# Kernel tuning notes

Hardware: AMD Instinct MI355X
Metric: run time of the kernel (lower is better)

## Reference

```python
"""Hybrid decoder layer (Hymba-style parallel head groups) over all positions at once.

Each layer:
  u = RMSNorm(h)
  one combined input projection of u -> columns partitioned into
    mLSTM group (4 heads): q, k (short causal conv + SiLU), v, output gate o, input gate i, forget gate f
    dilated sliding-window attention group (8 heads): q, k, v (QK-norm + rotary)
  mLSTM: chunkwise-parallel matrix memory with exponential input gate, sigmoid forget gate, max stabiliser
  attention: every head evaluates the three causal dilated patterns (128,1),(512,4),(2048,16);
             the three outputs are combined per position weighted by their softmax denominators
  concat(mLSTM heads, attention heads) -> one output projection -> residual
  u2 = RMSNorm(h); SwiGLU FFN -> residual

Inputs: x (BATCH, SEQ, D_MODEL) float32 plus per-layer parameters stacked over DEPTH.
Output: (BATCH, SEQ, D_MODEL).
"""
import jax
import jax.numpy as jnp
from jax import lax
import numpy as np

D_MODEL = 2048
BATCH = 2
SEQ = 4096
DEPTH = 1

M_HEADS = 4
A_HEADS = 8
M_V_DIM = D_MODEL // 2 // M_HEADS
M_QK_DIM = M_V_DIM // 2
A_HEAD_DIM = D_MODEL // 2 // A_HEADS
M_CHUNK = 64
CONV_WIDTH = 4
GATE_CAP = 15.0
ATTN_PATTERNS = ((128, 1), (512, 4), (2048, 16))
ROPE_THETA = 10000.0
NORM_EPS = 1e-6
D_FF = ((8 * D_MODEL + 3 * 256 - 1) // (3 * 256)) * 256
M_QK_WIDTH = M_HEADS * M_QK_DIM
M_V_WIDTH = M_HEADS * M_V_DIM
A_WIDTH = A_HEADS * A_HEAD_DIM
MIX_WIDTH = M_V_WIDTH + A_WIDTH
SPLIT_SIZES = (M_QK_WIDTH, M_QK_WIDTH, M_V_WIDTH, M_V_WIDTH, M_HEADS, M_HEADS, A_WIDTH, A_WIDTH, A_WIDTH)
IN_WIDTH = 2 * M_QK_WIDTH + 2 * M_V_WIDTH + 2 * M_HEADS + 3 * A_WIDTH


def rms_norm(x, w):
    xf = x.astype(jnp.float32)
    y = xf * lax.rsqrt(jnp.mean(xf * xf, axis=-1, keepdims=True) + NORM_EPS)
    return y * w.astype(jnp.float32)


def to_heads(t, n_heads):
    b, s, _ = t.shape
    return t.reshape(b, s, n_heads, -1).transpose(0, 2, 1, 3)


def from_heads(t):
    b, h, s, d = t.shape
    return t.transpose(0, 2, 1, 3).reshape(b, s, h * d)


def soft_cap(z):
    return GATE_CAP * jnp.tanh(z / GATE_CAP)


def causal_short_conv(x, w, b):
    k_width = w.shape[0]
    s = x.shape[1]
    xp = jnp.pad(x, ((0, 0), (k_width - 1, 0), (0, 0)))
    y = b
    for j in range(k_width):
        y = y + w[j] * xp[:, j:j + s]
    return y


def rope_tables(s, dim):
    inv_freq = ROPE_THETA ** (-jnp.arange(0, dim, 2, dtype=jnp.float32) / dim)
    ang = jnp.arange(s, dtype=jnp.float32)[:, None] * inv_freq[None, :]
    return jnp.cos(ang), jnp.sin(ang)


def apply_rope(x, cos, sin):
    half = x.shape[-1] // 2
    x1, x2 = x[..., :half], x[..., half:]
    return jnp.concatenate([x1 * cos - x2 * sin, x2 * cos + x1 * sin], axis=-1)


def mlstm_chunkwise(q, k, v, i_pre, f_pre):
    """q,k (B,H,S,Dk), v (B,H,S,Dv), i_pre/f_pre (B,H,S) -> h (B,H,S,Dv), all float32."""
    b, h, s, dk = q.shape
    dv = v.shape[-1]
    L = M_CHUNK
    nc = s // L
    q = q.reshape(b, h, nc, L, dk) * (dk ** -0.5)
    k = k.reshape(b, h, nc, L, dk)
    v = v.reshape(b, h, nc, L, dv)
    log_i = i_pre.reshape(b, h, nc, L)
    log_f = jax.nn.log_sigmoid(f_pre).reshape(b, h, nc, L)
    cum_f = jnp.cumsum(log_f, axis=-1)
    g = cum_f[..., -1]
    a = g[..., None] - cum_f + log_i
    m_loc = jnp.max(a, axis=-1)
    w_state = jnp.exp(a - m_loc[..., None])
    kv_c = jnp.einsum('bhcl,bhcld,bhcle->bhcde', w_state, k, v)
    n_c = jnp.einsum('bhcl,bhcld->bhcd', w_state, k)

    def step(carry, inp):
        c_st, n_st, m_st = carry
        kv, nn, ml, gg = inp
        m_new = jnp.maximum(gg + m_st, ml)
        s_old = jnp.exp(gg + m_st - m_new)
        s_new = jnp.exp(ml - m_new)
        c_new = s_old[..., None, None] * c_st + s_new[..., None, None] * kv
        n_new = s_old[..., None] * n_st + s_new[..., None] * nn
        return (c_new, n_new, m_new), (c_st, n_st, m_st)

    init = (jnp.zeros((b, h, dk, dv), jnp.float32), jnp.zeros((b, h, dk), jnp.float32),
            jnp.zeros((b, h), jnp.float32))
    xs = (jnp.moveaxis(kv_c, 2, 0), jnp.moveaxis(n_c, 2, 0), jnp.moveaxis(m_loc, 2, 0), jnp.moveaxis(g, 2, 0))
    _, (c_prev, n_prev, m_prev) = lax.scan(step, init, xs)
    c_prev = jnp.moveaxis(c_prev, 0, 2)
    n_prev = jnp.moveaxis(n_prev, 0, 2)
    m_prev = jnp.moveaxis(m_prev, 0, 2)

    causal = jnp.tril(jnp.ones((L, L), dtype=bool))
    d_log = cum_f[..., :, None] - cum_f[..., None, :] + log_i[..., None, :]
    d_log = jnp.where(causal, d_log, -jnp.inf)
    inter_log = cum_f + m_prev[..., None]
    m_t = jnp.maximum(inter_log, jnp.max(d_log, axis=-1))
    p_intra = jnp.exp(d_log - m_t[..., None])
    w_inter = jnp.exp(inter_log - m_t)
    s_qk = jnp.einsum('bhctd,bhcsd->bhcts', q, k) * p_intra
    num = (w_inter[..., None] * jnp.einsum('bhctd,bhcde->bhcte', q, c_prev)
           + jnp.einsum('bhcts,bhcse->bhcte', s_qk, v))
    den = w_inter * jnp.einsum('bhctd,bhcd->bhct', q, n_prev) + jnp.sum(s_qk, axis=-1)
    out = num / jnp.maximum(jnp.abs(den), jnp.exp(-m_t))[..., None]
    return out.reshape(b, h, s, dv)


def dilated_window_attention(q, k, v, window, dilation):
    """Causal: query t attends to t, t-d, ..., t-window. q,k,v (B,H,S,Dh) float32.
    Returns output (B,H,S,Dh) and log softmax denominator (B,H,S)."""
    b, h, s, dh = q.shape
    w_sub = window // dilation
    L = s // dilation
    nb = -(-L // w_sub)
    lp = nb * w_sub

    def to_sub(t):
        t = t.reshape(b, h, L, dilation, dh).transpose(0, 1, 3, 2, 4)
        return jnp.pad(t, ((0, 0), (0, 0), (0, 0), (0, lp - L), (0, 0)))

    def band(t):
        t = jnp.pad(t, ((0, 0), (0, 0), (0, 0), (w_sub, 0), (0, 0))).reshape(b, h, dilation, nb + 1, w_sub, dh)
        return jnp.concatenate([t[:, :, :, :-1], t[:, :, :, 1:]], axis=4)

    qb = to_sub(q).reshape(b, h, dilation, nb, w_sub, dh)
    kb = band(to_sub(k))
    vb = band(to_sub(v))
    scores = jnp.einsum('bhrnqd,bhrnkd->bhrnqk', qb, kb) * (dh ** -0.5)
    qi = jnp.arange(w_sub)[:, None]
    kj = jnp.arange(2 * w_sub)[None, :]
    blk = jnp.arange(nb)[:, None, None]
    dist = qi + w_sub - kj
    valid = (dist >= 0) & (dist <= w_sub) & (blk * w_sub + kj - w_sub >= 0)
    scores = jnp.where(valid, scores, -jnp.inf)
    m = jnp.max(scores, axis=-1, keepdims=True)
    p = jnp.exp(scores - m)
    den = jnp.sum(p, axis=-1)
    o = jnp.einsum('bhrnqk,bhrnkd->bhrnqd', p, vb) / den[..., None]
    lse = m[..., 0] + jnp.log(den)
    o = o.reshape(b, h, dilation, lp, dh)[:, :, :, :L].transpose(0, 1, 3, 2, 4).reshape(b, h, s, dh)
    lse = lse.reshape(b, h, dilation, lp)[:, :, :, :L].transpose(0, 1, 3, 2).reshape(b, h, s)
    return o, lse


def setup_inputs(seed: int = 0) -> dict:
    key = jax.random.key(seed)
    ks = jax.random.split(key, 20)
    f32 = jnp.float32

    def nrm(k, shape, scale):
        return jax.random.normal(k, shape, f32) * scale

    return {
        "x": nrm(ks[0], (BATCH, SEQ, D_MODEL), 1.0),
        "norm1_w": 1.0 + nrm(ks[1], (DEPTH, D_MODEL), 0.02),
        "w_in": nrm(ks[2], (DEPTH, D_MODEL, IN_WIDTH), D_MODEL ** -0.5),
        "conv_w": nrm(ks[3], (DEPTH, CONV_WIDTH, 2 * M_QK_WIDTH), CONV_WIDTH ** -0.5),
        "conv_b": nrm(ks[4], (DEPTH, 2 * M_QK_WIDTH), 0.01),
        "igate_b": nrm(ks[5], (DEPTH, M_HEADS), 0.1),
        "fgate_b": jnp.linspace(3.0, 6.0, M_HEADS, dtype=f32) + nrm(ks[6], (DEPTH, M_HEADS), 0.1),
        "q_norm_w": 1.0 + nrm(ks[7], (DEPTH, A_HEAD_DIM), 0.02),
        "k_norm_w": 1.0 + nrm(ks[8], (DEPTH, A_HEAD_DIM), 0.02),
        "mlstm_norm_w": 1.0 + nrm(ks[9], (DEPTH, M_HEADS, M_V_DIM), 0.02),
        "attn_norm_w": 1.0 + nrm(ks[10], (DEPTH, A_HEADS, A_HEAD_DIM), 0.02),
        "w_out": nrm(ks[11], (DEPTH, MIX_WIDTH, D_MODEL), MIX_WIDTH ** -0.5),
        "norm2_w": 1.0 + nrm(ks[12], (DEPTH, D_MODEL), 0.02),
        "w_gate": nrm(ks[13], (DEPTH, D_MODEL, D_FF), D_MODEL ** -0.5),
        "w_up": nrm(ks[14], (DEPTH, D_MODEL, D_FF), D_MODEL ** -0.5),
        "w_down": nrm(ks[15], (DEPTH, D_FF, D_MODEL), D_FF ** -0.5),
    }


def reference(x, norm1_w, w_in, conv_w, conv_b, igate_b, fgate_b, q_norm_w, k_norm_w,
              mlstm_norm_w, attn_norm_w, w_out, norm2_w, w_gate, w_up, w_down):
    dtype = x.dtype
    s = x.shape[1]
    cos, sin = rope_tables(s, A_HEAD_DIM)
    split_points = np.cumsum(SPLIT_SIZES)[:-1].tolist()
    h = x
    for l in range(DEPTH):
        u = rms_norm(h, norm1_w[l]).astype(dtype)
        proj = jnp.matmul(u, w_in[l]).astype(jnp.float32)
        mq, mk, mv, mo, mi, mf, aq, ak, av = jnp.split(proj, split_points, axis=-1)

        qk = jax.nn.silu(causal_short_conv(jnp.concatenate([mq, mk], axis=-1),
                                           conv_w[l].astype(jnp.float32), conv_b[l].astype(jnp.float32)))
        mq, mk = qk[..., :M_QK_WIDTH], qk[..., M_QK_WIDTH:]
        i_pre = soft_cap(mi + igate_b[l].astype(jnp.float32)).transpose(0, 2, 1)
        f_pre = soft_cap(mf + fgate_b[l].astype(jnp.float32)).transpose(0, 2, 1)
        hm = mlstm_chunkwise(to_heads(mq, M_HEADS), to_heads(mk, M_HEADS), to_heads(mv, M_HEADS), i_pre, f_pre)
        hm = rms_norm(hm, mlstm_norm_w[l][:, None, :])
        hm = from_heads(hm) * jax.nn.sigmoid(mo)

        qa = apply_rope(rms_norm(to_heads(aq, A_HEADS), q_norm_w[l]), cos, sin)
        ka = apply_rope(rms_norm(to_heads(ak, A_HEADS), k_norm_w[l]), cos, sin)
        va = to_heads(av, A_HEADS)
        outs = []
        lses = []
        for window, dilation in ATTN_PATTERNS:
            o_p, lse_p = dilated_window_attention(qa, ka, va, window, dilation)
            outs.append(o_p)
            lses.append(lse_p)
        alpha = jax.nn.softmax(jnp.stack(lses, axis=0), axis=0)
        ha = jnp.einsum('pbhs,pbhsd->bhsd', alpha, jnp.stack(outs, axis=0))
        ha = from_heads(rms_norm(ha, attn_norm_w[l][:, None, :]))

        mix = jnp.concatenate([hm, ha], axis=-1).astype(dtype)
        h = h + jnp.matmul(mix, w_out[l])

        u2 = rms_norm(h, norm2_w[l]).astype(dtype)
        ff = jax.nn.silu(jnp.matmul(u2, w_gate[l])) * jnp.matmul(u2, w_up[l])
        h = h + jnp.matmul(ff, w_down[l])
    return h.astype(dtype)
```

## Files before the change

kernel.hip:

```cpp
#include <hip/hip_runtime.h>
#include <cstdio>
#include <cstdint>

#define LAS __attribute__((address_space(3)))
#define GAS __attribute__((address_space(1)))
typedef unsigned short bf16;
typedef short bf16x8 __attribute__((ext_vector_type(8)));
typedef short s16x4 __attribute__((ext_vector_type(4)));
typedef float f32x4 __attribute__((ext_vector_type(4)));
typedef float f32x2 __attribute__((ext_vector_type(2)));
typedef unsigned u32x4 __attribute__((ext_vector_type(4)));
typedef unsigned u32x2 __attribute__((ext_vector_type(2)));
typedef __bf16 bf16x2_t __attribute__((ext_vector_type(2)));

constexpr int BATCH = 2, SEQ = 4096, DM = 2048, MTOK = BATCH * SEQ;
constexpr int INW = 6152, NPROJ = 6144, DFF = 5632, NGU = 2 * DFF;
constexpr int PC_MQ = 0, PC_MK = 512, PC_MO = 1024, PC_MV = 2048, PC_AQ = 3072, PC_AK = 4096, PC_AV = 5120;
constexpr float NORM_EPS = 1e-6f;
constexpr int NWAVES = 8;

constexpr size_t MiB = 1u << 20;
constexpr size_t WS_CTL = 0, CTL_ZERO_BYTES = 32 * 1024;
constexpr size_t WS_GLI = 1 * MiB;
constexpr size_t WS_GLF = WS_GLI + 128 * 1024;
// ... 531 lines not shown
        const size_t trow = (size_t)(b * SEQ + tq[gi]);
        if (!FINAL) {
            bf16* pp = po0 + trow * 1024 + h * 128 + g * 8;
#pragma unroll
            for (int np = 0; np < 4; ++np) { const f32x4 va = o[gi][2 * np] * inv, vb = o[gi][2 * np + 1] * inv; u32x4 ww; ww.x = cvtpk(va[0], va[1]); ww.y = cvtpk(va[2], va[3]); ww.z = cvtpk(vb[0], vb[1]); ww.w = cvtpk(vb[2], vb[3]);
                if (!dry) *(u32x4*)(pp + 32 * np) = ww; }
            if (g == 0 && !dry) pl0[trow * 8 + h] = lse2;
        } else {
            bf16* qrow = proj + trow * NPROJ + PC_AQ + h * 128;
            float ss = 0.f;
#pragma unroll
            for (int nf = 0; nf < 8; ++nf) { const f32x4 v = o[gi][nf] * inv; o[gi][nf] = v; ss += (v[0] * v[0] + v[1] * v[1]) + (v[2] * v[2] + v[3] * v[3]); }
            ss = xg_sum(ss);
            const float rn = __builtin_amdgcn_rsqf(ss * (1.0f / 128.0f) + NORM_EPS);
#pragma unroll
            for (int nf = 0; nf < 8; ++nf) { const int e = 16 * nf + 4 * g; const f32x4 w = *(const f32x4*)(anw + h * 128 + e); const f32x4 v = o[gi][nf] * rn * w;
                u32x2 ww; ww.x = cvtpk(v[0], v[1]); ww.y = cvtpk(v[2], v[3]); if (!dry) *(u32x2*)(qrow + e) = ww; }
        }
    }
}

#ifndef PROBE_PHASE
#define PROBE_PHASE -1
#endif
#define REP_BEGIN(k) for (int rep_ = (PROBE_PHASE == (k)) ? 0 : 1; rep_ < 2; ++rep_) { const bool dry = (rep_ == 0) && (a.dry != 0); (void)dry; \
    int tid = threadIdx.x; asm volatile("" : "+v"(tid)); const int lane = tid & 63, wave = __builtin_amdgcn_readfirstlane(tid >> 6); \
    const int gw = vcu * NWAVES + wave, gt = vcu * (NWAVES * 64) + tid; (void)lane; (void)wave; (void)gw; (void)gt;
#define REP_END }

__global__ void __launch_bounds__(NWAVES * 64, 2) hymba_fwd(Args a) {
    extern __shared__ __attribute__((aligned(16))) unsigned char lds_raw[];
    LAS unsigned char* lds = (LAS unsigned char*)lds_raw;
    volatile LAS unsigned* MISC = (volatile LAS unsigned*)(lds + MISC_OFF);
    const int tid = threadIdx.x, lane = tid & 63, wave = __builtin_amdgcn_readfirstlane(tid >> 6);
    const int G = gridDim.x; const int bx = blockIdx.x; const int vcu = (G % 8 == 0) ? (bx % 8) * (G / 8) + bx / 8 : bx;
    unsigned char* ws = a.ws;
    unsigned* ctl = (unsigned*)(ws + WS_CTL);
    float* gli = (float*)(ws + WS_GLI); float* glf = (float*)(ws + WS_GLF); float* sumsq = (float*)(ws + WS_SUMSQ);
    float* msc_g = (float*)(ws + WS_MSC); float* msc_ml = msc_g + 512; float* msc_mp = msc_g + 1024;
    float* ncb = (float*)(ws + WS_NC);
    float* rcos = (float*)(ws + WS_COS); float* rsin = (float*)(ws + WS_SIN);
    bf16* WinT = (bf16*)(ws + WS_WIN); bf16* kvT = (bf16*)(ws + WS_KV); bf16* Ub = (bf16*)(ws + WS_U); bf16* H1b = (bf16*)(ws + WS_U);
    bf16* proj = (bf16*)(ws + WS_PROJ); bf16* FF = (bf16*)(ws + WS_PROJ);
    bf16* op0 = (bf16*)(ws + WS_OP0); bf16* op1 = (bf16*)(ws + WS_OP1); float* pl0 = (float*)(ws + WS_PL0); float* pl1 = (float*)(ws + WS_PL1);
    bf16* WoutT = (bf16*)(ws + WS_WOUT); bf16* WguT = (bf16*)(ws + WS_WGU); bf16* WdnT = (bf16*)(ws + WS_WDN);

    for (int u = tid; u < (LDS_BYTES - MISC_OFF) / 4; u += NWAVES * 64) ((LAS unsigned*)(lds + MISC_OFF))[u] = 0u;
    __syncthreads();
    XcdBarrier bar = xcd_barrier_post(ctl + CW_BAR, MISC + 8);
    const int NGW = G * NWAVES, NGT = G * NWAVES * 64;

    REP_BEGIN(0)
        for (int i = gt; i < MTOK; i += NGT) sumsq[i] = 0.f;
        for (int i = gt; i < SEQ * 64; i += NGT) {
            const int pos = i >> 6, fi = i & 63;
            const float invf = (float)exp2(-(double)fi * (13.287712379549449 / 64.0));
            const float ang = (float)pos * invf;
            const double rev = (double)ang * 0.15915494309189535; const double fr_ = rev - rint(rev);
            const float ar = (float)(fr_ * 6.283185307179586);
            rcos[i] = cosf(ar); rsin[i] = sinf(ar);
        }
        {
            LAS float* scr = (LAS float*)(lds + wave * 16384);
            constexpr int I_IN = (DM / 64) * (NPROJ / 32), I_OUT = (DM / 64) * (DM / 32), I_GU = (DM / 64) * (NGU / 32), I_DN = (DFF / 64) * (DM / 32);
            constexpr int NITEMS = I_IN + I_OUT + I_GU;
            auto decode = [&](int it) -> TItem {
                TItem t; int r = it;
                if (r < I_IN) { const int nblk = NPROJ / 32, kb = r / nblk, nb = r % nblk; t = TItem{a.w_in, WinT, nullptr, INW, DM, win_src_col(nb * 32), nb * 32, kb * 64}; return t; } r -= I_IN;
                if (r < I_OUT) { const int nblk = DM / 32, kb = r / nblk, nb = r % nblk; t = TItem{a.w_out, WoutT, nullptr, DM, DM, nb * 32, nb * 32, kb * 64}; return t; } r -= I_OUT;
                { const int nblk = NGU / 32, kb = r / nblk, nb = r % nblk; const int nd = nb * 32, pn = nd >> 8, j = nd & 255;
                    t = TItem{(j < 128) ? a.w_gate : a.w_up, WguT, a.norm2_w, DFF, DM, pn * 128 + (j & 127), nd, kb * 64}; return t; }
            };
            int it = gw;
            if (it < NITEMS) {
                TItem cur = decode(it); f32x4 vc[8]; titem_load(cur, vc, lane);
                for (;;) {
                    const int nx = it + NGW; const bool more = nx < NITEMS;
                    TItem nt = cur; f32x4 vn[8];
                    if (more) { nt = decode(nx); titem_load(nt, vn, lane); }
                    titem_finish(cur, vc, scr, lane);
                    if (!more) break;
                    cur = nt; it = nx;
#pragma unroll
                    for (int i = 0; i < 8; ++i) vc[i] = vn[i];
                }
            }
        }
        __syncthreads();
        LAS float* wg = (LAS float*)lds;
        for (int k = tid; k < DM; k += NWAVES * 64) { const f32x4 g0 = *(const f32x4*)(a.w_in + (size_t)k * INW + 3072), g1 = *(const f32x4*)(a.w_in + (size_t)k * INW + 3076);
            wg[0 * DM + k] = g0[0]; wg[1 * DM + k] = g0[1]; wg[2 * DM + k] = g0[2]; wg[3 * DM + k] = g0[3];
            wg[4 * DM + k] = g1[0]; wg[5 * DM + k] = g1[1]; wg[6 * DM + k] = g1[2]; wg[7 * DM + k] = g1[3]; }
        __syncthreads();
        for (int m = gw; m < MTOK; m += NGW) {
            const f32x4* xr = (const f32x4*)(a.x + (size_t)m * DM) + lane; const f32x4* wr_ = (const f32x4*)a.norm1_w + lane;
            f32x4 v[8]; float s = 0.f;
#pragma unroll
            for (int j = 0; j < 8; ++j) { v[j] = __builtin_nontemporal_load(xr + 64 * j); s += (v[j][0] * v[j][0] + v[j][1] * v[j][1]) + (v[j][2] * v[j][2] + v[j][3] * v[j][3]); }
            const float rstd = __builtin_amdgcn_rsqf(wave_sum(s) * (1.0f / DM) + NORM_EPS);
            u32x2* o8 = (u32x2*)(Ub + (size_t)m * DM) + lane;
#pragma unroll
            for (int j = 0; j < 8; ++j) { v[j] = v[j] * rstd * wr_[64 * j]; u32x2 w; w.x = cvtpk(v[j][0], v[j][1]); w.y = cvtpk(v[j][2], v[j][3]); o8[64 * j] = w; }
            float z = 0.f;
#pragma unroll 1
            for (int gi = 0; gi < 8; ++gi) { float t = 0.f;
#pragma unroll
                for (int j = 0; j < 8; ++j) { const f32x4 w4 = *(const LAS f32x4*)(wg + gi * DM + 256 * j + 4 * lane); t += (v[j][0] * w4[0] + v[j][1] * w4[1]) + (v[j][2] * w4[2] + v[j][3] * w4[3]); }
                t = wave_sum(t); z = (lane == gi) ? t : z; }
            if (lane < 8) {
                const int hh = lane & 3;
                if (lane < 4) { gli[m * 4 + hh] = 15.0f * tanhf((z + a.igate_b[hh]) * (1.0f / 15.0f)); }
                else { const float fp = 15.0f * tanhf((z + a.fgate_b[hh]) * (1.0f / 15.0f)); glf[m * 4 + hh] = -log1pf(expf(-fp)); }
            }
        }
    REP_END
    xcd_barrier(bar);

    REP_BEGIN(1)
        pg8::Gemm g{Ub, WinT, MTOK, NPROJ, DM, DM}; pg8::StaticOrder S; S.init(MTOK, NPROJ, G, bx);
        pg8::EpiBf16 E{proj, NPROJ};
        pg8::gemm_phase<pg8::EpiBf16, true>(lds, g, S, E);
    REP_END
    xcd_barrier(bar);

    REP_BEGIN(2)
        {
            const int c0 = 4 * (tid & 15), rstride = NGT >> 4;
            for (int which = 0; which < 2; ++which) {
                const float* nw = which ? a.k_norm_w : a.q_norm_w; const int colb = which ? PC_AK : PC_AQ;
                const f32x4 w1 = *(const f32x4*)(nw + c0), w2 = *(const f32x4*)(nw + 64 + c0);
                for (int idx0 = gt >> 4; idx0 < MTOK * 8; idx0 += 4 * rstride) {
                    u32x2 r1[4], r2[4]; f32x4 cs[4], sn[4];
#pragma unroll
                    for (int q = 0; q < 4; ++q) { const int idx = idx0 + q * rstride;
                        if (idx < MTOK * 8) { const int m = idx >> 3, hh = idx & 7, pos = m & (SEQ - 1); const bf16* kp = proj + (size_t)m * NPROJ + colb + hh * 128;
                            r1[q] = *(const u32x2*)(kp + c0); r2[q] = *(const u32x2*)(kp + 64 + c0); cs[q] = *(const f32x4*)(rcos + pos * 64 + c0); sn[q] = *(const f32x4*)(rsin + pos * 64 + c0); } }
#pragma unroll
                    for (int q = 0; q < 4; ++q) { const int idx = idx0 + q * rstride;
                        if (idx < MTOK * 8) { const int m = idx >> 3, hh = idx & 7; bf16* kp = proj + (size_t)m * NPROJ + colb + hh * 128;
                            float x1[4] = {bf_lo(r1[q].x), bf_hi(r1[q].x), bf_lo(r1[q].y), bf_hi(r1[q].y)}, x2[4] = {bf_lo(r2[q].x), bf_hi(r2[q].x), bf_lo(r2[q].y), bf_hi(r2[q].y)};
                            float ss = 0.f;
#pragma unroll
                            for (int e = 0; e < 4; ++e) ss += x1[e] * x1[e] + x2[e] * x2[e];
                            ss = row16_sum(ss);
                            const float rk = __builtin_amdgcn_rsqf(ss * (1.0f / 128.0f) + NORM_EPS);
                            float o1[4], o2[4];
#pragma unroll
                            for (int e = 0; e < 4; ++e) { const float y1 = x1[e] * rk * w1[e], y2 = x2[e] * rk * w2[e]; o1[e] = y1 * cs[q][e] - y2 * sn[q][e]; o2[e] = y2 * cs[q][e] + y1 * sn[q][e]; }
                            u32x2 wv; wv.x = cvtpk(o1[0], o1[1]); wv.y = cvtpk(o1[2], o1[3]); if (!dry) *(u32x2*)(kp + c0) = wv;
                            wv.x = cvtpk(o2[0], o2[1]); wv.y = cvtpk(o2[2], o2[3]); if (!dry) *(u32x2*)(kp + 64 + c0) = wv; } }
                }
            }
        }
        LAS unsigned char* KW = lds; LAS unsigned char* VT = lds + 18432;
        const int g = lane >> 4, qp = (lane & 15) >> 2, p = lane & 3;
        for (int u = vcu; u < 512; u += G) {
            const int b = u >> 8, h = (u >> 6) & 3, c = u & 63;
            const int tok = b * SEQ + c * 64 + lane;
            const float li = gli[tok * 4 + h], lf = glf[tok * 4 + h];
            u32x4 rawk[2][4], vv[4];
            conv_issue(proj, b, c, PC_MK + h * 128, tid, rawk);
            v_issue(proj, b, c, h, tid, vv);
            const float cf = scan_add64(lf, lane);
            const float gsum = __shfl(cf, 63);
            const float av = gsum - cf + li;
            const float ml = wave_max(av);
            const float wst = __expf(av - ml);
            if (tid == 0) { msc_g[u] = gsum; msc_ml[u] = ml; }
            conv_finish<true>(rawk, a.conv_w, a.conv_b, c, 512 + h * 128, 1.0f, wst, KW, tid);
            v_store(vv, VT, tid);
            __syncthreads();
            f32x4 acc[8][2];
#pragma unroll
            for (int df = 0; df < 8; ++df) { acc[df][0] = (f32x4){0.f, 0.f, 0.f, 0.f}; acc[df][1] = (f32x4){0.f, 0.f, 0.f, 0.f}; }
#pragma unroll
            for (int kk = 0; kk < 2; ++kk) {
                bf16x8 bfr[2];
#pragma unroll
                for (int ef = 0; ef < 2; ++ef) { const int col = 32 * wave + 16 * ef + 4 * p;
                    bfr[ef] = cat4(vtr(VT + (32 * kk + 4 * g + qp) * 544 + col * 2), vtr(VT + (32 * kk + 16 + 4 * g + qp) * 544 + col * 2)); }
#pragma unroll
                for (int df = 0; df < 8; ++df) { const int col = 16 * df + 4 * p;
                    const bf16x8 af = cat4(vtr(KW + (32 * kk + 4 * g + qp) * 288 + col * 2), vtr(KW + (32 * kk + 16 + 4 * g + qp) * 288 + col * 2));
                    acc[df][0] = MFMA16(af, bfr[0], acc[df][0]); acc[df][1] = MFMA16(af, bfr[1], acc[df][1]); }
            }
#pragma unroll
            for (int ef = 0; ef < 2; ++ef) { const int e = 32 * wave + 16 * ef + (lane & 15);
#pragma unroll
                for (int df = 0; df < 8; ++df) { const f32x4 v = acc[df][ef]; u32x2 w; w.x = cvtpk(v[0], v[1]); w.y = cvtpk(v[2], v[3]);
                    *(u32x2*)(kvT + ((size_t)u * 256 + e) * 128 + 16 * df + 4 * g) = w; } }
            if (tid < 128) { float nsum = 0.f;
#pragma unroll 8
                for (int l = 0; l < 64; ++l) nsum += __uint_as_float((unsigned)(*(const LAS unsigned short*)(KW + l * 288 + tid * 2)) << 16);
                ncb[u * 128 + tid] = nsum; }
            __syncthreads();
        }
    REP_END
    xcd_barrier(bar);

    REP_BEGIN(3)
        LAS float* sg = (LAS float*)lds; LAS float* sml = sg + 512;
        for (int i = tid; i < 512; i += NWAVES * 64) { sg[i] = msc_g[i]; sml[i] = msc_ml[i]; }
        __syncthreads();
        for (int id = gt; id < 8 * 16384; id += NGT) {
            const int bh = id >> 14, pi = id & 16383;
            unsigned* base = (unsigned*)kvT + (size_t)bh * 64 * 16384 + pi;
            float c0 = 0.f, c1 = 0.f, m = 0.f;
#pragma unroll 1
            for (int cb = 0; cb < 64; cb += 32) {
                unsigned xv[32];
#pragma unroll
                for (int i = 0; i < 32; ++i) xv[i] = base[(size_t)(cb + i) * 16384];
#pragma unroll
                for (int i = 0; i < 32; ++i) {
                    const float gg = sg[bh * 64 + cb + i], ml = sml[bh * 64 + cb + i];
                    const float mn = fmaxf(gg + m, ml), so = __expf(gg + m - mn), sn = __expf(ml - mn);
                    if (!dry) base[(size_t)(cb + i) * 16384] = cvtpk(c0, c1);
                    c0 = so * c0 + sn * bf_lo(xv[i]); c1 = so * c1 + sn * bf_hi(xv[i]); m = mn;
                }
            }
        }
        for (int id = gt; id < 8 * 128; id += NGT) {
            const int bh = id >> 7, dd = id & 127; float n = 0.f, m = 0.f;
            float* nb_ = ncb + (size_t)bh * 64 * 128 + dd;
#pragma unroll 1
            for (int cb = 0; cb < 64; cb += 32) {
                float xv[32];
#pragma unroll
                for (int i = 0; i < 32; ++i) xv[i] = nb_[(cb + i) * 128];
#pragma unroll
                for (int i = 0; i < 32; ++i) {
                    const float gg = sg[bh * 64 + cb + i], ml = sml[bh * 64 + cb + i];
                    const float mn = fmaxf(gg + m, ml), so = __expf(gg + m - mn), sn = __expf(ml - mn);
                    if (!dry) nb_[(cb + i) * 128] = n;
                    if (dd == 0) msc_mp[bh * 64 + cb + i] = m;
                    n = so * n + sn * xv[i]; m = mn;
                }
            }
        }
        __syncthreads();
    REP_END
    REP_BEGIN(4)
        for (int pidx = vcu; pidx < 512; pidx += G) {
            AUnit ua, ub;
            { const int u = pidx; ua = AUnit{u >> 8, (u >> 5) & 7, 4, (u >> 3) & 3, u & 7, op0, pl0}; }
            { const int v = pidx; const int bb = v >> 8; ub = AUnit{bb, (v >> 5) & 7, 16, (v >> 1) & 15, (v ^ bb) & 1, op1, pl1}; }
            attn_pair<false>(proj, rcos, rsin, a.q_norm_w, a.k_norm_w, a.attn_norm_w, ua, ub, lds, nullptr, nullptr, tid, dry);
        }
    REP_END
    xcd_barrier(bar);

    REP_BEGIN(5)
        LAS unsigned char* QT = lds; LAS unsigned char* KT = lds + 18432; LAS unsigned char* VT = lds + 36864;
        LAS float* NP = (LAS float*)(lds + 71680); LAS float* XCH = (LAS float*)(lds + 72192); LAS unsigned char* CP = lds + 72704;
        const int j = lane & 15, g = lane >> 4, qp = j >> 2, p = lane & 3;
        const int tf = wave & 3, eh = wave >> 2;
        for (int u = vcu; u < 512; u += G) {
            const int b = u >> 8, h = (u >> 6) & 3, c = u & 63;
            const int tok = b * SEQ + c * 64 + lane;
            const float li = gli[tok * 4 + h], lf = glf[tok * 4 + h];
            const float mprev = msc_mp[u];
            const bf16* csrc = kvT + (size_t)u * 256 * 128 + (size_t)(tid >> 4) * 128 + (tid & 15) * 8;
            u32x4 rawq[2][4], rawk[2][4], vv[4], cv[8];
            conv_issue(proj, b, c, PC_MQ + h * 128, tid, rawq);
            conv_issue(proj, b, c, PC_MK + h * 128, tid, rawk);
            v_issue(proj, b, c, h, tid, vv);
#pragma unroll
            for (int it = 0; it < 8; ++it) cv[it] = *(const u32x4*)(csrc + (size_t)it * 32 * 128);
            float npv = 0.f; if (tid < 128) npv = ncb[u * 128 + tid];
            const float cf = scan_add64(lf, lane);
            const float bvec = li - cf;
            const float pm = scan_max64(bvec, lane);
            const float Mv = fmaxf(mprev, pm);
            const float wiv = __expf(mprev - Mv), emtv = __expf(-cf - Mv);
            conv_finish<false>(rawq, a.conv_w, a.conv_b, c, h * 128, 0.08838834764831845f, 0.f, QT, tid);
            conv_finish<false>(rawk, a.conv_w, a.conv_b, c, 512 + h * 128, 1.0f, 0.f, KT, tid);
            v_store(vv, VT, tid);
#pragma unroll
            for (int it = 0; it < 8; ++it) *(LAS u32x4*)(CP + (it * 32 + (tid >> 4)) * 288 + (tid & 15) * 16) = cv[it];
            const int t_ = 16 * (wave & 3) + j;
            const bf16* orow_ = proj + (size_t)(b * SEQ + c * 64 + t_) * NPROJ;
            u32x2 mo_pre[8];
#pragma unroll
            for (int ef = 0; ef < 8; ++ef) mo_pre[ef] = *(const u32x2*)(orow_ + PC_MO + h * 256 + 128 * eh + 16 * ef + 4 * g);
            if (tid < 128) NP[tid] = npv;
            __syncthreads();
            const int t = 16 * tf + j;
            const float M_t = __shfl(Mv, t), wi_t = __shfl(wiv, t), emt_t = __shfl(emtv, t);
            bf16x8 qf[4];
#pragma unroll
            for (int ks = 0; ks < 4; ++ks) qf[ks] = *(const LAS bf16x8*)(QT + t * 288 + (32 * ks + 8 * g) * 2);
            float sp[4][4]; float rowsum = 0.f;
#pragma unroll
            for (int sf = 0; sf < 4; ++sf) {
                f32x4 sa = {0.f, 0.f, 0.f, 0.f};
#pragma unroll
                for (int ks = 0; ks < 4; ++ks) { const bf16x8 kfr = *(const LAS bf16x8*)(KT + (16 * sf + j) * 288 + (32 * ks + 8 * g) * 2); sa = MFMA16(kfr, qf[ks], sa); }
#pragma unroll
                for (int rg = 0; rg < 4; ++rg) { const int sidx = 16 * sf + 4 * g + rg; const float bs = __shfl(bvec, sidx);
                    const float pv = (sidx <= t) ? __expf(bs - M_t) : 0.f; sp[sf][rg] = sa[rg] * pv; rowsum += sp[sf][rg]; }
            }
            bf16x8 pb[2];
#pragma unroll
            for (int kk = 0; kk < 2; ++kk) { float tmp[8] = {sp[2 * kk][0], sp[2 * kk][1], sp[2 * kk][2], sp[2 * kk][3], sp[2 * kk + 1][0], sp[2 * kk + 1][1], sp[2 * kk + 1][2], sp[2 * kk + 1][3]};
                const u32x4 w = pack8(tmp); pb[kk] = __builtin_bit_cast(bf16x8, w); }
            f32x4 ai[8], ae[8];
#pragma unroll
            for (int ef = 0; ef < 8; ++ef) { ai[ef] = (f32x4){0.f, 0.f, 0.f, 0.f}; ae[ef] = (f32x4){0.f, 0.f, 0.f, 0.f}; }
#pragma unroll
            for (int kk = 0; kk < 2; ++kk) {
#pragma unroll
                for (int ef = 0; ef < 8; ++ef) { const int col = 128 * eh + 16 * ef + 4 * p;
                    const bf16x8 af = cat4(vtr(VT + (32 * kk + 4 * g + qp) * 544 + col * 2), vtr(VT + (32 * kk + 16 + 4 * g + qp) * 544 + col * 2));
                    ai[ef] = MFMA16(af, pb[kk], ai[ef]); }
            }
#pragma unroll
            for (int ef = 0; ef < 8; ++ef) {
#pragma unroll
                for (int ks = 0; ks < 4; ++ks) { const bf16x8 cfr = *(const LAS bf16x8*)(CP + (128 * eh + 16 * ef + j) * 288 + (32 * ks + 8 * g) * 2); ae[ef] = MFMA16(cfr, qf[ks], ae[ef]); }
            }
            float qn = 0.f;
#pragma unroll
            for (int ks = 0; ks < 4; ++ks) { float qv[8]; unpack8(__builtin_bit_cast(u32x4, qf[ks]), qv);
#pragma unroll
                for (int e = 0; e < 8; ++e) qn += qv[e] * NP[32 * ks + 8 * g + e]; }
            qn = xg_sum(qn);
            rowsum = xg_sum(rowsum);
            const float den = wi_t * qn + rowsum;
            const float dinv = __builtin_amdgcn_rcpf(fmaxf(fabsf(den), emt_t));
            float ssq = 0.f;
#pragma unroll
            for (int ef = 0; ef < 8; ++ef) { ai[ef] = (ae[ef] * wi_t + ai[ef]) * dinv; ssq += (ai[ef][0] * ai[ef][0] + ai[ef][1] * ai[ef][1]) + (ai[ef][2] * ai[ef][2] + ai[ef][3] * ai[ef][3]); }
            ssq = xg_sum(ssq);
            if (g == 0) XCH[eh * 64 + t] = ssq;
            __syncthreads();
            const float rn = __builtin_amdgcn_rsqf((XCH[t] + XCH[64 + t]) * (1.0f / 256.0f) + NORM_EPS);
            bf16* orow = proj + (size_t)(b * SEQ + c * 64 + t) * NPROJ;
#pragma unroll
            for (int ef = 0; ef < 8; ++ef) { const int e = 128 * eh + 16 * ef + 4 * g;
                const f32x4 nw = *(const f32x4*)(a.mlstm_norm_w + h * 256 + e);
                const u32x2 mo = mo_pre[ef];
                const float mof[4] = {bf_lo(mo.x), bf_hi(mo.x), bf_lo(mo.y), bf_hi(mo.y)};
                float r4[4];
#pragma unroll
                for (int e2 = 0; e2 < 4; ++e2) r4[e2] = ai[ef][e2] * rn * nw[e2] * __builtin_amdgcn_rcpf(1.0f + __expf(-mof[e2]));
                u32x2 w; w.x = cvtpk(r4[0], r4[1]); w.y = cvtpk(r4[2], r4[3]); if (!dry) *(u32x2*)(orow + PC_MV + h * 256 + e) = w; }
            __syncthreads();
        }
        for (int pidx = vcu; pidx < 256; pidx += G) {
            const AUnit ua{0, (pidx >> 5) & 7, 1, 0, pidx & 31, op0, pl0}, ub{1, (pidx >> 5) & 7, 1, 0, pidx & 31, op0, pl0};
            attn_pair<true>(proj, rcos, rsin, a.q_norm_w, a.k_norm_w, a.attn_norm_w, ua, ub, lds, op1, pl1, tid, dry);
        }
    REP_END
    xcd_barrier(bar);

    REP_BEGIN(6)
        pg8::Gemm g{proj + PC_MV, WoutT, MTOK, DM, DM, NPROJ}; pg8::StaticOrder S; S.init(MTOK, DM, G, bx);
        pg8::EpiRes1 E{a.x, a.out, H1b, sumsq, DM, dry};
        pg8::gemm_phase<pg8::EpiRes1, false>(lds, g, S, E);
    REP_END
    xcd_barrier(bar);

    REP_BEGIN(7)
        pg8::Gemm g{H1b, WguT, MTOK, NGU, DM, DM}; pg8::StaticOrder S; S.init(MTOK, NGU, G, bx);
        LAS float* rsl = (LAS float*)(lds + RING_BYTES);
        { pg8::Unit uu; for (int i = 0; i < 8 && S.next(i, uu); ++i) if (tid < 256) rsl[i * 256 + tid] = __builtin_amdgcn_rsqf(sumsq[uu.pm * 256 + tid] * (1.0f / DM) + NORM_EPS); }
        __syncthreads();
        pg8::EpiSwiGLU E{FF, DFF, rsl, sumsq};
        pg8::gemm_phase<pg8::EpiSwiGLU, true>(lds, g, S, E);
        if (rep_ == 1) {
            const int nfull = (MTOK / 256) * (NGU / 256) - 5 * G;
            const int nidle = G - nfull;
            if (G == 256 ? (bx >= nfull) : true) {
                LAS float* scr = (LAS float*)(lds + wave * 16384);
                constexpr int I_DN = (DFF / 64) * (DM / 32);
                const int w0 = (G == 256) ? (bx - nfull) * NWAVES + wave : gw, nw = (G == 256) ? nidle * NWAVES : NGW;
                for (int it = w0; it < I_DN; it += nw) { const int nblk = DM / 32, kb = it / nblk, nb = it % nblk;
                    const TItem t{a.w_down, WdnT, nullptr, DM, DFF, nb * 32, nb * 32, kb * 64}; f32x4 v[8]; titem_load(t, v, lane); titem_finish(t, v, scr, lane); }
            }
        }
    REP_END
    xcd_barrier(bar);

    REP_BEGIN(8)
        pg8::Gemm g{FF, WdnT, MTOK, DM, DFF, DFF}; pg8::StaticOrder S; S.init(MTOK, DM, G, bx);
        pg8::EpiRes2 E{H1b, a.out, DM, dry};
        pg8::gemm_phase<pg8::EpiRes2, false>(lds, g, S, E);
    REP_END
}

extern "C" void kernel_launch(void* const* d_in, const int* in_sizes, int n_in, void* d_out, int out_size, void* d_ws, size_t ws_size, hipStream_t stream) {
    static int grid = 0;
    if (grid == 0) {
        if (n_in != 16 || in_sizes[0] != MTOK * DM || out_size != MTOK * DM || ws_size < WS_END) { fprintf(stderr, "kernel_launch: unexpected shapes (n_in %d in0 %d out %d ws %zu)\n", n_in, n_in > 0 ? in_sizes[0] : -1, out_size, ws_size); grid = -1; return; }
        int dev = 0, cus = 0;
        if (hipGetDevice(&dev) != hipSuccess || hipDeviceGetAttribute(&cus, hipDeviceAttributeMultiprocessorCount, dev) != hipSuccess || cus <= 0) cus = 256;
        if (hipFuncSetAttribute((const void*)hymba_fwd, hipFuncAttributeMaxDynamicSharedMemorySize, LDS_BYTES) != hipSuccess) { fprintf(stderr, "kernel_launch: hipFuncSetAttribute failed\n"); grid = -1; return; }
        (void)hipGetLastError();
        grid = cus;
    }
    if (grid < 0) return;
    if (hipMemsetAsync((char*)d_ws + WS_CTL, 0, CTL_ZERO_BYTES, stream) != hipSuccess) { fprintf(stderr, "kernel_launch: memset failed\n"); return; }
    Args a{};
    a.x = (const float*)d_in[0]; a.norm1_w = (const float*)d_in[1]; a.w_in = (const float*)d_in[2]; a.conv_w = (const float*)d_in[3]; a.conv_b = (const float*)d_in[4];
    a.igate_b = (const float*)d_in[5]; a.fgate_b = (const float*)d_in[6]; a.q_norm_w = (const float*)d_in[7]; a.k_norm_w = (const float*)d_in[8];
    a.mlstm_norm_w = (const float*)d_in[9]; a.attn_norm_w = (const float*)d_in[10]; a.w_out = (const float*)d_in[11]; a.norm2_w = (const float*)d_in[12];
    a.w_gate = (const float*)d_in[13]; a.w_up = (const float*)d_in[14]; a.w_down = (const float*)d_in[15];
    a.out = (float*)d_out; a.ws = (unsigned char*)d_ws; a.dry = (PROBE_PHASE >= 0) ? 1 : 0;
    hipLaunchKernelGGL(hymba_fwd, dim3(grid), dim3(NWAVES * 64), LDS_BYTES, stream, a);
}
```

Baseline: 851.2 us.

## Process mLSTM chunk pairs: 128-token state summaries with in-LDS intra-pair state update

The mLSTM chunk-state stage now summarizes pairs of 64-token chunks (128 tokens) per unit, which halves the number of stored KV states and the length of the sequential cross-chunk scan. The output stage handles each pair in two passes. After the first chunk it updates the carried C and n state in LDS with a gated K^T V product, so the second chunk sees the correct state. This removes half the scan work and global state traffic. In exchange the output stage gets an extra MFMA update and more syncs, and the summary stage does double-length GEMMs per unit with fewer units for parallelism.

```diff
diff --git a/kernel.hip b/kernel.hip
--- a/kernel.hip
+++ b/kernel.hip
@@ -707,29 +707,29 @@
                 }
             }
         }
-        LAS unsigned char* KW = lds; LAS unsigned char* VT = lds + 18432;
+        LAS unsigned char* KW = lds; LAS unsigned char* VT = lds + 36864;
         const int g = lane >> 4, qp = (lane & 15) >> 2, p = lane & 3;
-        for (int u = vcu; u < 512; u += G) {
-            const int b = u >> 8, h = (u >> 6) & 3, c = u & 63;
-            const int tok = b * SEQ + c * 64 + lane;
-            const float li = gli[tok * 4 + h], lf = glf[tok * 4 + h];
-            u32x4 rawk[2][4], vv[4];
-            conv_issue(proj, b, c, PC_MK + h * 128, tid, rawk);
-            v_issue(proj, b, c, h, tid, vv);
-            const float cf = scan_add64(lf, lane);
-            const float gsum = __shfl(cf, 63);
-            const float av = gsum - cf + li;
-            const float ml = wave_max(av);
-            const float wst = __expf(av - ml);
-            if (tid == 0) { msc_g[u] = gsum; msc_ml[u] = ml; }
-            conv_finish<true>(rawk, a.conv_w, a.conv_b, c, 512 + h * 128, 1.0f, wst, KW, tid);
-            v_store(vv, VT, tid);
+        for (int u = vcu; u < 256; u += G) {
+            const int b = u >> 7, h = (u >> 5) & 3, c0 = 2 * (u & 31);
+            const int tok = b * SEQ + c0 * 64 + lane;
+            const float liA = gli[tok * 4 + h], lfA = glf[tok * 4 + h], liB = gli[(tok + 64) * 4 + h], lfB = glf[(tok + 64) * 4 + h];
+            u32x4 rawA[2][4], rawB[2][4], vA[4], vB[4];
+            conv_issue(proj, b, c0, PC_MK + h * 128, tid, rawA); v_issue(proj, b, c0, h, tid, vA);
+            conv_issue(proj, b, c0 + 1, PC_MK + h * 128, tid, rawB); v_issue(proj, b, c0 + 1, h, tid, vB);
+            const float cfA = scan_add64(lfA, lane), cfB = scan_add64(lfB, lane);
+            const float gA = __shfl(cfA, 63), gB = __shfl(cfB, 63);
+            const float avA = gA - cfA + liA + gB, avB = gB - cfB + liB;
+            const float ml = wave_max(fmaxf(avA, avB));
+            const float wA = __expf(avA - ml), wB = __expf(avB - ml);
+            if (tid == 0) { msc_g[u] = gA + gB; msc_ml[u] = ml; }
+            conv_finish<true>(rawA, a.conv_w, a.conv_b, c0, 512 + h * 128, 1.0f, wA, KW, tid); v_store(vA, VT, tid);
+            conv_finish<true>(rawB, a.conv_w, a.conv_b, c0 + 1, 512 + h * 128, 1.0f, wB, KW + 64 * 288, tid); v_store(vB, VT + 64 * 544, tid);
             __syncthreads();
             f32x4 acc[8][2];
 #pragma unroll
             for (int df = 0; df < 8; ++df) { acc[df][0] = (f32x4){0.f, 0.f, 0.f, 0.f}; acc[df][1] = (f32x4){0.f, 0.f, 0.f, 0.f}; }
 #pragma unroll
-            for (int kk = 0; kk < 2; ++kk) {
+            for (int kk = 0; kk < 4; ++kk) {
                 bf16x8 bfr[2];
 #pragma unroll
                 for (int ef = 0; ef < 2; ++ef) { const int col = 32 * wave + 16 * ef + 4 * p;
@@ -746,7 +746,7 @@
                     *(u32x2*)(kvT + ((size_t)u * 256 + e) * 128 + 16 * df + 4 * g) = w; } }
             if (tid < 128) { float nsum = 0.f;
 #pragma unroll 8
-                for (int l = 0; l < 64; ++l) nsum += __uint_as_float((unsigned)(*(const LAS unsigned short*)(KW + l * 288 + tid * 2)) << 16);
+                for (int l = 0; l < 128; ++l) nsum += __uint_as_float((unsigned)(*(const LAS unsigned short*)(KW + l * 288 + tid * 2)) << 16);
                 ncb[u * 128 + tid] = nsum; }
             __syncthreads();
         }
@@ -754,43 +754,37 @@
     xcd_barrier(bar);
 
     REP_BEGIN(3)
-        LAS float* sg = (LAS float*)lds; LAS float* sml = sg + 512;
-        for (int i = tid; i < 512; i += NWAVES * 64) { sg[i] = msc_g[i]; sml[i] = msc_ml[i]; }
+        LAS float* sg = (LAS float*)lds; LAS float* sml = sg + 256;
+        for (int i = tid; i < 256; i += NWAVES * 64) { sg[i] = msc_g[i]; sml[i] = msc_ml[i]; }
         __syncthreads();
         for (int id = gt; id < 8 * 16384; id += NGT) {
             const int bh = id >> 14, pi = id & 16383;
-            unsigned* base = (unsigned*)kvT + (size_t)bh * 64 * 16384 + pi;
+            unsigned* base = (unsigned*)kvT + (size_t)bh * 32 * 16384 + pi;
             float c0 = 0.f, c1 = 0.f, m = 0.f;
-#pragma unroll 1
-            for (int cb = 0; cb < 64; cb += 32) {
-                unsigned xv[32];
-#pragma unroll
-                for (int i = 0; i < 32; ++i) xv[i] = base[(size_t)(cb + i) * 16384];
-#pragma unroll
-                for (int i = 0; i < 32; ++i) {
-                    const float gg = sg[bh * 64 + cb + i], ml = sml[bh * 64 + cb + i];
-                    const float mn = fmaxf(gg + m, ml), so = __expf(gg + m - mn), sn = __expf(ml - mn);
-                    if (!dry) base[(size_t)(cb + i) * 16384] = cvtpk(c0, c1);
-                    c0 = so * c0 + sn * bf_lo(xv[i]); c1 = so * c1 + sn * bf_hi(xv[i]); m = mn;
-                }
+            unsigned xv[32];
+#pragma unroll
+            for (int i = 0; i < 32; ++i) xv[i] = base[(size_t)i * 16384];
+#pragma unroll
+            for (int i = 0; i < 32; ++i) {
+                const float gg = sg[bh * 32 + i], ml = sml[bh * 32 + i];
+                const float mn = fmaxf(gg + m, ml), so = __expf(gg + m - mn), sn = __expf(ml - mn);
+                if (!dry) base[(size_t)i * 16384] = cvtpk(c0, c1);
+                c0 = so * c0 + sn * bf_lo(xv[i]); c1 = so * c1 + sn * bf_hi(xv[i]); m = mn;
             }
         }
         for (int id = gt; id < 8 * 128; id += NGT) {
             const int bh = id >> 7, dd = id & 127; float n = 0.f, m = 0.f;
-            float* nb_ = ncb + (size_t)bh * 64 * 128 + dd;
-#pragma unroll 1
-            for (int cb = 0; cb < 64; cb += 32) {
-                float xv[32];
-#pragma unroll
-                for (int i = 0; i < 32; ++i) xv[i] = nb_[(cb + i) * 128];
-#pragma unroll
-                for (int i = 0; i < 32; ++i) {
-                    const float gg = sg[bh * 64 + cb + i], ml = sml[bh * 64 + cb + i];
-                    const float mn = fmaxf(gg + m, ml), so = __expf(gg + m - mn), sn = __expf(ml - mn);
-                    if (!dry) nb_[(cb + i) * 128] = n;
-                    if (dd == 0) msc_mp[bh * 64 + cb + i] = m;
-                    n = so * n + sn * xv[i]; m = mn;
-                }
+            float* nb_ = ncb + (size_t)bh * 32 * 128 + dd;
+            float xv[32];
+#pragma unroll
+            for (int i = 0; i < 32; ++i) xv[i] = nb_[i * 128];
+#pragma unroll
+            for (int i = 0; i < 32; ++i) {
+                const float gg = sg[bh * 32 + i], ml = sml[bh * 32 + i];
+                const float mn = fmaxf(gg + m, ml), so = __expf(gg + m - mn), sn = __expf(ml - mn);
+                if (!dry) nb_[i * 128] = n;
+                if (dd == 0) msc_mp[bh * 32 + i] = m;
+                n = so * n + sn * xv[i]; m = mn;
             }
         }
         __syncthreads();
@@ -808,99 +802,154 @@
     REP_BEGIN(5)
         LAS unsigned char* QT = lds; LAS unsigned char* KT = lds + 18432; LAS unsigned char* VT = lds + 36864;
         LAS float* NP = (LAS float*)(lds + 71680); LAS float* XCH = (LAS float*)(lds + 72192); LAS unsigned char* CP = lds + 72704;
+        LAS float* WL = (LAS float*)(lds + 146432);
         const int j = lane & 15, g = lane >> 4, qp = j >> 2, p = lane & 3;
         const int tf = wave & 3, eh = wave >> 2;
-        for (int u = vcu; u < 512; u += G) {
-            const int b = u >> 8, h = (u >> 6) & 3, c = u & 63;
-            const int tok = b * SEQ + c * 64 + lane;
-            const float li = gli[tok * 4 + h], lf = glf[tok * 4 + h];
-            const float mprev = msc_mp[u];
+        for (int u = vcu; u < 256; u += G) {
+            const int b = u >> 7, h = (u >> 5) & 3;
+            float mprev = msc_mp[u];
             const bf16* csrc = kvT + (size_t)u * 256 * 128 + (size_t)(tid >> 4) * 128 + (tid & 15) * 8;
-            u32x4 rawq[2][4], rawk[2][4], vv[4], cv[8];
-            conv_issue(proj, b, c, PC_MQ + h * 128, tid, rawq);
-            conv_issue(proj, b, c, PC_MK + h * 128, tid, rawk);
-            v_issue(proj, b, c, h, tid, vv);
-#pragma unroll
-            for (int it = 0; it < 8; ++it) cv[it] = *(const u32x4*)(csrc + (size_t)it * 32 * 128);
-            float npv = 0.f; if (tid < 128) npv = ncb[u * 128 + tid];
-            const float cf = scan_add64(lf, lane);
-            const float bvec = li - cf;
-            const float pm = scan_max64(bvec, lane);
-            const float Mv = fmaxf(mprev, pm);
-            const float wiv = __expf(mprev - Mv), emtv = __expf(-cf - Mv);
-            conv_finish<false>(rawq, a.conv_w, a.conv_b, c, h * 128, 0.08838834764831845f, 0.f, QT, tid);
-            conv_finish<false>(rawk, a.conv_w, a.conv_b, c, 512 + h * 128, 1.0f, 0.f, KT, tid);
-            v_store(vv, VT, tid);
-#pragma unroll
-            for (int it = 0; it < 8; ++it) *(LAS u32x4*)(CP + (it * 32 + (tid >> 4)) * 288 + (tid & 15) * 16) = cv[it];
-            const int t_ = 16 * (wave & 3) + j;
-            const bf16* orow_ = proj + (size_t)(b * SEQ + c * 64 + t_) * NPROJ;
-            u32x2 mo_pre[8];
-#pragma unroll
-            for (int ef = 0; ef < 8; ++ef) mo_pre[ef] = *(const u32x2*)(orow_ + PC_MO + h * 256 + 128 * eh + 16 * ef + 4 * g);
-            if (tid < 128) NP[tid] = npv;
-            __syncthreads();
-            const int t = 16 * tf + j;
-            const float M_t = __shfl(Mv, t), wi_t = __shfl(wiv, t), emt_t = __shfl(emtv, t);
-            bf16x8 qf[4];
-#pragma unroll
-            for (int ks = 0; ks < 4; ++ks) qf[ks] = *(const LAS bf16x8*)(QT + t * 288 + (32 * ks + 8 * g) * 2);
-            float sp[4][4]; float rowsum = 0.f;
-#pragma unroll
-            for (int sf = 0; sf < 4; ++sf) {
-                f32x4 sa = {0.f, 0.f, 0.f, 0.f};
-#pragma unroll
-                for (int ks = 0; ks < 4; ++ks) { const bf16x8 kfr = *(const LAS bf16x8*)(KT + (16 * sf + j) * 288 + (32 * ks + 8 * g) * 2); sa = MFMA16(kfr, qf[ks], sa); }
-#pragma unroll
-                for (int rg = 0; rg < 4; ++rg) { const int sidx = 16 * sf + 4 * g + rg; const float bs = __shfl(bvec, sidx);
-                    const float pv = (sidx <= t) ? __expf(bs - M_t) : 0.f; sp[sf][rg] = sa[rg] * pv; rowsum += sp[sf][rg]; }
+#pragma unroll
+            for (int hh = 0; hh < 2; ++hh) {
+                const int c = 2 * (u & 31) + hh;
+                const int tok = b * SEQ + c * 64 + lane;
+                const float li = gli[tok * 4 + h], lf = glf[tok * 4 + h];
+                u32x4 rawq[2][4], rawk[2][4], vv[4], cv[8];
+                conv_issue(proj, b, c, PC_MQ + h * 128, tid, rawq);
+                conv_issue(proj, b, c, PC_MK + h * 128, tid, rawk);
+                v_issue(proj, b, c, h, tid, vv);
+                float npv = 0.f;
+                if (hh == 0) { if (tid < 128) npv = ncb[u * 128 + tid]; }
+                const float cf = scan_add64(lf, lane);
+                const float bvec = li - cf;
+                const float pm = scan_max64(bvec, lane);
+                const float Mv = fmaxf(mprev, pm);
+                const float wiv = __expf(mprev - Mv), emtv = __expf(-cf - Mv);
+                float so_u = 0.f, m_u = 0.f;
+                if (hh == 0) {
+                    const float gsum = __shfl(cf, 63);
+                    const float av = gsum + bvec;
+                    const float mlA = wave_max(av);
+                    m_u = fmaxf(gsum + mprev, mlA);
+                    so_u = __expf(gsum + mprev - m_u);
+                    if (wave == 0) WL[lane] = __expf(av - mlA) * __expf(mlA - m_u);
+                }
+                conv_finish<false>(rawq, a.conv_w, a.conv_b, c, h * 128, 0.08838834764831845f, 0.f, QT, tid);
+                if (hh == 0) {
+#pragma unroll
+                    for (int it = 0; it < 8; ++it) cv[it] = *(const u32x4*)(csrc + (size_t)it * 32 * 128);
+                }
+                conv_finish<false>(rawk, a.conv_w, a.conv_b, c, 512 + h * 128, 1.0f, 0.f, KT, tid);
+                v_store(vv, VT, tid);
+                if (hh == 0) {
+#pragma unroll
+                    for (int it = 0; it < 8; ++it) *(LAS u32x4*)(CP + (it * 32 + (tid >> 4)) * 288 + (tid & 15) * 16) = cv[it];
+                    if (tid < 128) NP[tid] = npv;
+                }
+                const int t_ = 16 * (wave & 3) + j;
+                const bf16* orow_ = proj + (size_t)(b * SEQ + c * 64 + t_) * NPROJ;
+                u32x2 mo_pre[8];
+#pragma unroll
+                for (int ef = 0; ef < 8; ++ef) mo_pre[ef] = *(const u32x2*)(orow_ + PC_MO + h * 256 + 128 * eh + 16 * ef + 4 * g);
+                __syncthreads();
+                const int t = 16 * tf + j;
+                const float M_t = __shfl(Mv, t), wi_t = __shfl(wiv, t), emt_t = __shfl(emtv, t);
+                bf16x8 qf[4];
+#pragma unroll
+                for (int ks = 0; ks < 4; ++ks) qf[ks] = *(const LAS bf16x8*)(QT + t * 288 + (32 * ks + 8 * g) * 2);
+                float sp[4][4]; float rowsum = 0.f;
+#pragma unroll
+                for (int sf = 0; sf < 4; ++sf) {
+                    f32x4 sa = {0.f, 0.f, 0.f, 0.f};
+#pragma unroll
+                    for (int ks = 0; ks < 4; ++ks) { const bf16x8 kfr = *(const LAS bf16x8*)(KT + (16 * sf + j) * 288 + (32 * ks + 8 * g) * 2); sa = MFMA16(kfr, qf[ks], sa); }
+#pragma unroll
+                    for (int rg = 0; rg < 4; ++rg) { const int sidx = 16 * sf + 4 * g + rg; const float bs = __shfl(bvec, sidx);
+                        const float pv = (sidx <= t) ? __expf(bs - M_t) : 0.f; sp[sf][rg] = sa[rg] * pv; rowsum += sp[sf][rg]; }
+                }
+                bf16x8 pb[2];
+#pragma unroll
+                for (int kk = 0; kk < 2; ++kk) { float tmp[8] = {sp[2 * kk][0], sp[2 * kk][1], sp[2 * kk][2], sp[2 * kk][3], sp[2 * kk + 1][0], sp[2 * kk + 1][1], sp[2 * kk + 1][2], sp[2 * kk + 1][3]};
+                    const u32x4 w = pack8(tmp); pb[kk] = __builtin_bit_cast(bf16x8, w); }
+                f32x4 ai[8], ae[8];
+#pragma unroll
+                for (int ef = 0; ef < 8; ++ef) { ai[ef] = (f32x4){0.f, 0.f, 0.f, 0.f}; ae[ef] = (f32x4){0.f, 0.f, 0.f, 0.f}; }
+#pragma unroll
+                for (int kk = 0; kk < 2; ++kk) {
+#pragma unroll
+                    for (int ef = 0; ef < 8; ++ef) { const int col = 128 * eh + 16 * ef + 4 * p;
+                        const bf16x8 af = cat4(vtr(VT + (32 * kk + 4 * g + qp) * 544 + col * 2), vtr(VT + (32 * kk + 16 + 4 * g + qp) * 544 + col * 2));
+                        ai[ef] = MFMA16(af, pb[kk], ai[ef]); }
+                }
+#pragma unroll
+                for (int ef = 0; ef < 8; ++ef) {
+#pragma unroll
+                    for (int ks = 0; ks < 4; ++ks) { const bf16x8 cfr = *(const LAS bf16x8*)(CP + (128 * eh + 16 * ef + j) * 288 + (32 * ks + 8 * g) * 2); ae[ef] = MFMA16(cfr, qf[ks], ae[ef]); }
+                }
+                float qn = 0.f;
+#pragma unroll
+                for (int ks = 0; ks < 4; ++ks) { float qv[8]; unpack8(__builtin_bit_cast(u32x4, qf[ks]), qv);
+#pragma unroll
+                    for (int e = 0; e < 8; ++e) qn += qv[e] * NP[32 * ks + 8 * g + e]; }
+                qn = xg_sum(qn);
+                rowsum = xg_sum(rowsum);
+                const float den = wi_t * qn + rowsum;
+                const float dinv = __builtin_amdgcn_rcpf(fmaxf(fabsf(den), emt_t));
+                float ssq = 0.f;
+#pragma unroll
+                for (int ef = 0; ef < 8; ++ef) { ai[ef] = (ae[ef] * wi_t + ai[ef]) * dinv; ssq += (ai[ef][0] * ai[ef][0] + ai[ef][1] * ai[ef][1]) + (ai[ef][2] * ai[ef][2] + ai[ef][3] * ai[ef][3]); }
+                ssq = xg_sum(ssq);
+                if (g == 0) XCH[eh * 64 + t] = ssq;
+                __syncthreads();
+                const float rn = __builtin_amdgcn_rsqf((XCH[t] + XCH[64 + t]) * (1.0f / 256.0f) + NORM_EPS);
+                bf16* orow = proj + (size_t)(b * SEQ + c * 64 + t) * NPROJ;
+#pragma unroll
+                for (int ef = 0; ef < 8; ++ef) { const int e = 128 * eh + 16 * ef + 4 * g;
+                    const f32x4 nw = *(const f32x4*)(a.mlstm_norm_w + h * 256 + e);
+                    const u32x2 mo = mo_pre[ef];
+                    const float mof[4] = {bf_lo(mo.x), bf_hi(mo.x), bf_lo(mo.y), bf_hi(mo.y)};
+                    float r4[4];
+#pragma unroll
+                    for (int e2 = 0; e2 < 4; ++e2) r4[e2] = ai[ef][e2] * rn * nw[e2] * __builtin_amdgcn_rcpf(1.0f + __expf(-mof[e2]));
+                    u32x2 w; w.x = cvtpk(r4[0], r4[1]); w.y = cvtpk(r4[2], r4[3]); if (!dry) *(u32x2*)(orow + PC_MV + h * 256 + e) = w; }
+                if (hh == 0) {
+                    f32x4 acc[8][2]; f32x4 accn = {0.f, 0.f, 0.f, 0.f};
+#pragma unroll
+                    for (int df = 0; df < 8; ++df) { acc[df][0] = (f32x4){0.f, 0.f, 0.f, 0.f}; acc[df][1] = (f32x4){0.f, 0.f, 0.f, 0.f}; }
+#pragma unroll
+                    for (int kk = 0; kk < 2; ++kk) {
+                        const f32x4 wlo = *(const LAS f32x4*)(WL + 32 * kk + 4 * g), whi = *(const LAS f32x4*)(WL + 32 * kk + 16 + 4 * g);
+                        const float wrow[8] = {wlo[0], wlo[1], wlo[2], wlo[3], whi[0], whi[1], whi[2], whi[3]};
+                        bf16x8 bfr[2];
+#pragma unroll
+                        for (int ef = 0; ef < 2; ++ef) { const int col = 32 * wave + 16 * ef + 4 * p;
+                            const bf16x8 raw = cat4(vtr(VT + (32 * kk + 4 * g + qp) * 544 + col * 2), vtr(VT + (32 * kk + 16 + 4 * g + qp) * 544 + col * 2));
+                            float fv[8]; unpack8(__builtin_bit_cast(u32x4, raw), fv);
+#pragma unroll
+                            for (int e = 0; e < 8; ++e) fv[e] *= wrow[e];
+                            const u32x4 pw = pack8(fv); bfr[ef] = __builtin_bit_cast(bf16x8, pw); }
+                        float wc0[8];
+#pragma unroll
+                        for (int e = 0; e < 8; ++e) wc0[e] = (j == 0) ? wrow[e] : 0.f;
+                        const u32x4 pwn = pack8(wc0); const bf16x8 bwn = __builtin_bit_cast(bf16x8, pwn);
+#pragma unroll
+                        for (int df = 0; df < 8; ++df) { const int col = 16 * df + 4 * p;
+                            const bf16x8 af = cat4(vtr(KT + (32 * kk + 4 * g + qp) * 288 + col * 2), vtr(KT + (32 * kk + 16 + 4 * g + qp) * 288 + col * 2));
+                            acc[df][0] = MFMA16(af, bfr[0], acc[df][0]); acc[df][1] = MFMA16(af, bfr[1], acc[df][1]);
+                            if (df == wave) accn = MFMA16(af, bwn, accn); }
+                    }
+#pragma unroll
+                    for (int ef = 0; ef < 2; ++ef) { const int e = 32 * wave + 16 * ef + j;
+#pragma unroll
+                        for (int df = 0; df < 8; ++df) { LAS u32x2* cp_ = (LAS u32x2*)(CP + e * 288 + (16 * df + 4 * g) * 2); const u32x2 old = *cp_; const f32x4 v = acc[df][ef];
+                            u32x2 w; w.x = cvtpk(so_u * bf_lo(old.x) + v[0], so_u * bf_hi(old.x) + v[1]); w.y = cvtpk(so_u * bf_lo(old.y) + v[2], so_u * bf_hi(old.y) + v[3]); *cp_ = w; } }
+                    if (j == 0) {
+#pragma unroll
+                        for (int rg = 0; rg < 4; ++rg) { const int d_ = 16 * wave + 4 * g + rg; NP[d_] = so_u * NP[d_] + accn[rg]; } }
+                    mprev = m_u;
+                }
+                __syncthreads();
             }
-            bf16x8 pb[2];
-#pragma unroll
-            for (int kk = 0; kk < 2; ++kk) { float tmp[8] = {sp[2 * kk][0], sp[2 * kk][1], sp[2 * kk][2], sp[2 * kk][3], sp[2 * kk + 1][0], sp[2 * kk + 1][1], sp[2 * kk + 1][2], sp[2 * kk + 1][3]};
-                const u32x4 w = pack8(tmp); pb[kk] = __builtin_bit_cast(bf16x8, w); }
-            f32x4 ai[8], ae[8];
-#pragma unroll
-            for (int ef = 0; ef < 8; ++ef) { ai[ef] = (f32x4){0.f, 0.f, 0.f, 0.f}; ae[ef] = (f32x4){0.f, 0.f, 0.f, 0.f}; }
-#pragma unroll
-            for (int kk = 0; kk < 2; ++kk) {
-#pragma unroll
-                for (int ef = 0; ef < 8; ++ef) { const int col = 128 * eh + 16 * ef + 4 * p;
-                    const bf16x8 af = cat4(vtr(VT + (32 * kk + 4 * g + qp) * 544 + col * 2), vtr(VT + (32 * kk + 16 + 4 * g + qp) * 544 + col * 2));
-                    ai[ef] = MFMA16(af, pb[kk], ai[ef]); }
-            }
-#pragma unroll
-            for (int ef = 0; ef < 8; ++ef) {
-#pragma unroll
-                for (int ks = 0; ks < 4; ++ks) { const bf16x8 cfr = *(const LAS bf16x8*)(CP + (128 * eh + 16 * ef + j) * 288 + (32 * ks + 8 * g) * 2); ae[ef] = MFMA16(cfr, qf[ks], ae[ef]); }
-            }
-            float qn = 0.f;
-#pragma unroll
-            for (int ks = 0; ks < 4; ++ks) { float qv[8]; unpack8(__builtin_bit_cast(u32x4, qf[ks]), qv);
-#pragma unroll
-                for (int e = 0; e < 8; ++e) qn += qv[e] * NP[32 * ks + 8 * g + e]; }
-            qn = xg_sum(qn);
-            rowsum = xg_sum(rowsum);
-            const float den = wi_t * qn + rowsum;
-            const float dinv = __builtin_amdgcn_rcpf(fmaxf(fabsf(den), emt_t));
-            float ssq = 0.f;
-#pragma unroll
-            for (int ef = 0; ef < 8; ++ef) { ai[ef] = (ae[ef] * wi_t + ai[ef]) * dinv; ssq += (ai[ef][0] * ai[ef][0] + ai[ef][1] * ai[ef][1]) + (ai[ef][2] * ai[ef][2] + ai[ef][3] * ai[ef][3]); }
-            ssq = xg_sum(ssq);
-            if (g == 0) XCH[eh * 64 + t] = ssq;
-            __syncthreads();
-            const float rn = __builtin_amdgcn_rsqf((XCH[t] + XCH[64 + t]) * (1.0f / 256.0f) + NORM_EPS);
-            bf16* orow = proj + (size_t)(b * SEQ + c * 64 + t) * NPROJ;
-#pragma unroll
-            for (int ef = 0; ef < 8; ++ef) { const int e = 128 * eh + 16 * ef + 4 * g;
-                const f32x4 nw = *(const f32x4*)(a.mlstm_norm_w + h * 256 + e);
-                const u32x2 mo = mo_pre[ef];
-                const float mof[4] = {bf_lo(mo.x), bf_hi(mo.x), bf_lo(mo.y), bf_hi(mo.y)};
-                float r4[4];
-#pragma unroll
-                for (int e2 = 0; e2 < 4; ++e2) r4[e2] = ai[ef][e2] * rn * nw[e2] * __builtin_amdgcn_rcpf(1.0f + __expf(-mof[e2]));
-                u32x2 w; w.x = cvtpk(r4[0], r4[1]); w.y = cvtpk(r4[2], r4[3]); if (!dry) *(u32x2*)(orow + PC_MV + h * 256 + e) = w; }
-            __syncthreads();
         }
         for (int pidx = vcu; pidx < 256; pidx += G) {
             const AUnit ua{0, (pidx >> 5) & 7, 1, 0, pidx & 31, op0, pl0}, ub{1, (pidx >> 5) & 7, 1, 0, pidx & 31, op0, pl0};
```

Result: no change. 846.0 us (-0.6%).
